# Optimization experiments

Measured on AMD Instinct MI355X. Metric: run time of the kernel, lower is better.

## Reference

```python
"""One layer of a hybrid decoder trunk with parallel head groups (Hymba-style integration).

Layer (pre-RMSNorm everywhere, Conformer macaron):
  x = x + 0.5 * SwiGLU_1(RMSNorm(x))
  h = RMSNorm(x); u = h @ W_in   (one combined projection, columns partitioned among head groups)
     group A: differential attention, 4 heads (q/k dim 128 per map, v dim 256), QK-norm, partial rotary
     group B: stick-breaking attention, 8 heads of dim 128, no positional encoding, strictly causal
  x = x + concat(groupA_out, groupB_out) @ W_out
  x = x + 0.5 * SwiGLU_2(RMSNorm(x))
  x = RMSNorm(x)   (Conformer block-final norm)
Input x: (BATCH, SEQ, D_MODEL) float32. Output: (BATCH, SEQ, D_MODEL).
"""
import math
import jax, jax.numpy as jnp
from jax import lax
import numpy as np

D_MODEL = 2048
BATCH = 8
SEQ = 2048
DEPTH = 1

MIX_WIDTH = D_MODEL
DIFF_WIDTH = MIX_WIDTH // 2
SB_WIDTH = MIX_WIDTH - DIFF_WIDTH
DIFF_HEADS = 4
DIFF_QK_DIM = DIFF_WIDTH // (2 * DIFF_HEADS)
DIFF_V_DIM = 2 * DIFF_QK_DIM
SB_HEADS = 8
SB_HEAD_DIM = SB_WIDTH // SB_HEADS
D_FF = ((8 * D_MODEL // 3 + 255) // 256) * 256
ROPE_THETA = 500000.0
ROPE_DIM = DIFF_QK_DIM // 4
Q_BLOCK = 128
EPS = 1e-5
DIFF_QK_COLS = DIFF_HEADS * DIFF_QK_DIM
DIFF_V_COLS = DIFF_HEADS * DIFF_V_DIM
IN_COLS = 4 * DIFF_QK_COLS + DIFF_V_COLS + 3 * SB_WIDTH


def _rmsnorm(x, g):
    xf = x.astype(jnp.float32)
    y = xf * lax.rsqrt(jnp.mean(xf * xf, axis=-1, keepdims=True) + EPS)
    return (y * g.astype(jnp.float32)).astype(x.dtype)


def _swiglu(x, w_gate, w_up, w_down):
    return (jax.nn.silu(x @ w_gate) * (x @ w_up)) @ w_down


def _rope_tables(seq):
    pos = jnp.arange(seq, dtype=jnp.float32)
    inv_freq = ROPE_THETA ** (-jnp.arange(0, ROPE_DIM, 2, dtype=jnp.float32) / ROPE_DIM)
    ang = pos[:, None] * inv_freq[None, :]
    return jnp.cos(ang)[None, :, None, :], jnp.sin(ang)[None, :, None, :]


def _partial_rope(x, cos, sin):
    xf = x.astype(jnp.float32)
    half = ROPE_DIM // 2
    x1, x2, rest = xf[..., :half], xf[..., half:ROPE_DIM], xf[..., ROPE_DIM:]
    out = jnp.concatenate([x1 * cos - x2 * sin, x2 * cos + x1 * sin, rest], axis=-1)
    return out.astype(x.dtype)


def _softmax_map(q, k, mask, t0, t1):
    s = jnp.einsum('bqhd,bkhd->bhqk', q[:, t0:t1], k[:, :t1]).astype(jnp.float32) * (DIFF_QK_DIM ** -0.5)
    return jax.nn.softmax(jnp.where(mask, s, -jnp.inf), axis=-1)


def _diff_attention(q1, q2, k1, k2, v, lam):
    seq = q1.shape[1]
    vf = v.astype(jnp.float32)
    outs = []
    for i in range(seq // Q_BLOCK):
        t0, t1 = i * Q_BLOCK, (i + 1) * Q_BLOCK
        mask = jnp.arange(t0, t1)[:, None] >= jnp.arange(t1)[None, :]
        w = _softmax_map(q1, k1, mask, t0, t1) - lam * _softmax_map(q2, k2, mask, t0, t1)
        outs.append(jnp.einsum('bhqk,bkhd->bqhd', w, vf[:, :t1]))
    return jnp.concatenate(outs, axis=1)


def _stick_breaking(q, k, v):
    seq = q.shape[1]
    vf = v.astype(jnp.float32)
    scale = SB_HEAD_DIM ** -0.5
    outs = []
    for i in range(seq // Q_BLOCK):
        t0, t1 = i * Q_BLOCK, (i + 1) * Q_BLOCK
        mask = jnp.arange(t0, t1)[:, None] > jnp.arange(t1)[None, :]
        z = jnp.einsum('bqhd,bkhd->bhqk', q[:, t0:t1], k[:, :t1]).astype(jnp.float32) * scale
        log_1m_beta = jnp.where(mask, jax.nn.log_sigmoid(-z), 0.0)
        tail = lax.cumsum(log_1m_beta, axis=3, reverse=True) - log_1m_beta
        a = jnp.where(mask, jnp.exp(jax.nn.log_sigmoid(z) + tail), 0.0)
        outs.append(jnp.einsum('bhqk,bkhd->bqhd', a, vf[:, :t1]))
    return jnp.concatenate(outs, axis=1)


def setup_inputs(seed: int = 0) -> dict:
    key = jax.random.key(seed)
    ks = jax.random.split(key, 24)
    f32 = jnp.float32
    nrm = lambda k, shape, s: jax.random.normal(k, shape, f32) * s
    gain = lambda k, n: 1.0 + 0.01 * jax.random.normal(k, (DEPTH, n), f32)
    return {
        "x": jax.random.normal(ks[0], (BATCH, SEQ, D_MODEL), f32),
        "ffn1_norm": gain(ks[1], D_MODEL),
        "ffn1_w_gate": nrm(ks[2], (DEPTH, D_MODEL, D_FF), D_MODEL ** -0.5),
        "ffn1_w_up": nrm(ks[3], (DEPTH, D_MODEL, D_FF), D_MODEL ** -0.5),
        "ffn1_w_down": nrm(ks[4], (DEPTH, D_FF, D_MODEL), D_FF ** -0.5),
        "mix_norm": gain(ks[5], D_MODEL),
        "w_in": nrm(ks[6], (DEPTH, D_MODEL, IN_COLS), D_MODEL ** -0.5),
        "q_norm": gain(ks[7], DIFF_QK_DIM),
        "k_norm": gain(ks[8], DIFF_QK_DIM),
        "lambda_q1": nrm(ks[9], (DEPTH, DIFF_QK_DIM), 0.1),
        "lambda_k1": nrm(ks[10], (DEPTH, DIFF_QK_DIM), 0.1),
        "lambda_q2": nrm(ks[11], (DEPTH, DIFF_QK_DIM), 0.1),
        "lambda_k2": nrm(ks[12], (DEPTH, DIFF_QK_DIM), 0.1),
        "subln": gain(ks[13], DIFF_V_DIM),
        "w_out": nrm(ks[14], (DEPTH, MIX_WIDTH, D_MODEL), MIX_WIDTH ** -0.5),
        "ffn2_norm": gain(ks[15], D_MODEL),
        "ffn2_w_gate": nrm(ks[16], (DEPTH, D_MODEL, D_FF), D_MODEL ** -0.5),
        "ffn2_w_up": nrm(ks[17], (DEPTH, D_MODEL, D_FF), D_MODEL ** -0.5),
        "ffn2_w_down": nrm(ks[18], (DEPTH, D_FF, D_MODEL), D_FF ** -0.5),
        "final_norm": gain(ks[19], D_MODEL),
    }


def reference(x, ffn1_norm, ffn1_w_gate, ffn1_w_up, ffn1_w_down, mix_norm, w_in, q_norm, k_norm,
              lambda_q1, lambda_k1, lambda_q2, lambda_k2, subln, w_out,
              ffn2_norm, ffn2_w_gate, ffn2_w_up, ffn2_w_down, final_norm):
    b, s, _ = x.shape
    cos, sin = _rope_tables(s)
    for l in range(DEPTH):
        x = x + 0.5 * _swiglu(_rmsnorm(x, ffn1_norm[l]), ffn1_w_gate[l], ffn1_w_up[l], ffn1_w_down[l])

        u = _rmsnorm(x, mix_norm[l]) @ w_in[l]
        c = np.cumsum([0, DIFF_QK_COLS, DIFF_QK_COLS, DIFF_QK_COLS, DIFF_QK_COLS,
                       DIFF_V_COLS, SB_WIDTH, SB_WIDTH, SB_WIDTH]).tolist()
        q1, q2, k1, k2, dv, sq, sk, sv = [u[..., c[i]:c[i + 1]] for i in range(8)]

        def prep(t, g):
            t = t.reshape(b, s, DIFF_HEADS, DIFF_QK_DIM)
            return _partial_rope(_rmsnorm(t, g), cos, sin)
        q1, q2 = prep(q1, q_norm[l]), prep(q2, q_norm[l])
        k1, k2 = prep(k1, k_norm[l]), prep(k2, k_norm[l])
        dv = dv.reshape(b, s, DIFF_HEADS, DIFF_V_DIM)
        lambda_init = 0.8 - 0.6 * math.exp(-0.3 * l)
        lam = (jnp.exp(jnp.sum(lambda_q1[l].astype(jnp.float32) * lambda_k1[l].astype(jnp.float32)))
               - jnp.exp(jnp.sum(lambda_q2[l].astype(jnp.float32) * lambda_k2[l].astype(jnp.float32)))
               + lambda_init)
        a_out = _diff_attention(q1, q2, k1, k2, dv, lam)
        a_out = _rmsnorm(a_out, subln[l]) * (1.0 - lambda_init)
        a_out = a_out.reshape(b, s, DIFF_WIDTH).astype(x.dtype)

        sq = sq.reshape(b, s, SB_HEADS, SB_HEAD_DIM)
        sk = sk.reshape(b, s, SB_HEADS, SB_HEAD_DIM)
        sv = sv.reshape(b, s, SB_HEADS, SB_HEAD_DIM)
        b_out = _stick_breaking(sq, sk, sv).reshape(b, s, SB_WIDTH).astype(x.dtype)

        x = x + jnp.concatenate([a_out, b_out], axis=-1) @ w_out[l]

        x = x + 0.5 * _swiglu(_rmsnorm(x, ffn2_norm[l]), ffn2_w_gate[l], ffn2_w_up[l], ffn2_w_down[l])

        x = _rmsnorm(x, final_norm[l])
    return x
```

## Files before the change

kernel.hip:

```cpp
#include <hip/hip_cooperative_groups.h>
#include <hip/hip_runtime.h>
#include <cstdio>
#include <cstdint>
namespace pg8 {
#define PG8_LAS __attribute__((address_space(3)))
typedef unsigned short bf16_t;
typedef short bf16x8 __attribute__((ext_vector_type(8)));
typedef float f32x4 __attribute__((ext_vector_type(4)));
typedef unsigned u32x4 __attribute__((ext_vector_type(4)));
constexpr int BM = 256, BK = 64, HALF = 128, HTB = HALF * BK * 2  , STAGE_BYTES = 8 * HTB, NXCD = 8, WGM = 8;

__host__ __device__ __forceinline__ int lds_byte(int r, int c) { const int st = (r >> 4) * 2 + (c >> 5), rr = r & 15, cc = c & 31, ob = rr * 64 + cc * 2; return st * 1024 + (ob ^ (((ob >> 9) & 1) << 5)); }
__host__ __device__ __forceinline__ void stage_rc(int b, int& R, int& C) { const int st = b / 1024, sb = b % 1024, swz = sb ^ (((sb >> 9) & 1) << 5); R = (st >> 1) * 16 + swz / 64; C = (st & 1) * 32 + (swz % 64) / 2; }
__host__ __device__ __forceinline__ int perm32(int rho) { const int n = rho >> 4, i = rho & 15; return 8 * (i >> 2) + 4 * n + (i & 3); }

struct Unit { int pm, pn; };
struct Gemm { const bf16_t* A; const bf16_t* Bt; int M, N, K; };

struct StaticOrder {
    int nM, nN, nwg, G, c;
    __host__ __device__ void init(int M, int N, int G_, int c_) { nM = M / BM; nN = N / BM; nwg = nM * nN; G = G_; c = c_; }
    __host__ __device__ bool next(int i, Unit& u) const {
        const long L = (long)i * G + c; if (L >= nwg) return false;
        int wgid = (int)L; { const int q = nwg / NXCD, r = nwg % NXCD, xcd = wgid % NXCD, off = wgid / NXCD; wgid = (xcd < r ? xcd * (q + 1) : r * (q + 1) + (xcd - r) * q) + off; }
// ... 12 lines not shown
    f32x2 q = t * 0.5307027145f + (-0.7265760135f); q = q * t + 0.7107068705f; q = q * t + (-0.142248368f); q = q * t + 0.127414796f; q = q * t;
    const f32x2 s = (v * v) * (-0.72134752044f);
    f32x2 e; e.x = __builtin_amdgcn_exp2f(s.x); e.y = __builtin_amdgcn_exp2f(s.y);
    const f32x2 m = v * (q * e), r = v - m;
    f32x2 o; o.x = v.x < 0.f ? m.x : r.x; o.y = v.y < 0.f ? m.y : r.y; return o;
}

template <int ACT  > struct EpiBf16 {
    static constexpr bool PERM = true, AFTER_DRAIN = false; static_assert(ACT == 0 || ACT == 1, "EpiBf16: ACT is 0 (none) or 1 (gelu_pk)");
    bf16_t* O; int ldc; const float* bias; int split_cols; size_t split_stride; float scale0;
    __device__ __forceinline__ void operator()(const f32x4 (&acc)[2][2][4][2], const Unit& u, int wr, int wc, int fr, int fq) const {
        const int row0 = u.pm * BM + wr * 64 + fr; int colt = u.pn * BM; bf16_t* base = O;
        float sc = 1.f; if (split_cols) { const int t = colt / split_cols; base += (size_t)t * split_stride; colt -= t * split_cols; if (t == 0) sc = scale0; }
        const int col0 = colt + wc * 32 + 8 * fq, bcol0 = u.pn * BM + wc * 32 + 8 * fq;
        f32x4 bv[2][2];
#pragma unroll
        for (int bj = 0; bj < 2; ++bj)
#pragma unroll
            for (int n = 0; n < 2; ++n) bv[bj][n] = bias ? *(const f32x4*)(bias + bcol0 + bj * HALF + 4 * n) : (f32x4){0.f, 0.f, 0.f, 0.f};
#pragma unroll
        for (int ai = 0; ai < 2; ++ai)
#pragma unroll
            for (int m = 0; m < 4; ++m) { bf16_t* rowp = base + (size_t)(row0 + ai * HALF + m * 16) * ldc + col0;
#pragma unroll
                for (int bj = 0; bj < 2; ++bj) { f32x4 v0 = acc[ai][bj][m][0] + bv[bj][0], v1 = acc[ai][bj][m][1] + bv[bj][1];
                    if (ACT == 1) { f32x2 a = gelu_pk((f32x2){v0[0], v0[1]}), b = gelu_pk((f32x2){v0[2], v0[3]}), c = gelu_pk((f32x2){v1[0], v1[1]}), d = gelu_pk((f32x2){v1[2], v1[3]});
                        v0 = (f32x4){a.x, a.y, b.x, b.y}; v1 = (f32x4){c.x, c.y, d.x, d.y}; }
                    v0 = v0 * sc; v1 = v1 * sc; u32x4 w; w.x = cvt_pk_bf16(v0[0], v0[1]); w.y = cvt_pk_bf16(v0[2], v0[3]); w.z = cvt_pk_bf16(v1[0], v1[1]); w.w = cvt_pk_bf16(v1[2], v1[3]);
                    *(u32x4*)(rowp + bj * HALF) = w; } }
    }
};

template <class Epi, class Sched, bool ALIGN_EPI = false, bool SP2 = false>
__device__ __forceinline__ void gemm_phase(PG8_LAS unsigned char* lds, const Gemm g, const Sched& S, const Epi& E, int wid0) {
    int tid_ = wid0 * 64 + (int)__builtin_amdgcn_mbcnt_hi(~0u, __builtin_amdgcn_mbcnt_lo(~0u, 0u)); asm volatile("" : "+v"(tid_));
    const int tid = tid_, wid = __builtin_amdgcn_readfirstlane(tid >> 6), lane = tid & 63, wr = wid >> 2, wc = wid & 3, fr = lane & 15, fq = lane >> 4;
    const int K = g.K, nt = K / BK;
    unsigned voffA[2], voffB[2];
#pragma unroll
    for (int i = 0; i < 2; ++i) { int R, C; stage_rc(tid * 16 + i * 8192, R, C); const int Rb = Epi::PERM ? ((R & ~31) + perm32(R & 31)) : R;
        voffA[i] = (unsigned)(R * K + C) * 2u; voffB[i] = (unsigned)(Rb * K + C) * 2u; }
    const size_t kstep = (size_t)(BK * 2);
    const size_t hstep = (size_t)HALF * K * 2;
    const size_t tstep = 2 * hstep;
    const unsigned ldsw = (unsigned)wid * 1024u;
    const int aoff = lds_byte(wr * 64 + fr, fq * 8), boff = lds_byte(wc * 32 + fr, fq * 8);
#define PG8_SA(b, h) (((b) * 2 + (h)) * HTB)
#define PG8_SB(b, h) ((4 + (b) * 2 + (h)) * HTB)
#define PG8_STAGE(bufoff, gbase, voff) do { _Pragma("unroll") for (int _i = 0; _i < 2; ++_i) \
        __builtin_amdgcn_global_load_lds((const unsigned*)((const char*)(gbase) + (voff)[_i]), (PG8_LAS unsigned*)(lds + (bufoff) + ldsw + _i * 8192), 16, 0, 0); } while (0)
#define PG8_LDA(dst, b, h) do { _Pragma("unroll") for (int m = 0; m < 4; ++m) _Pragma("unroll") for (int k = 0; k < 2; ++k) dst[m][k] = *(const PG8_LAS bf16x8*)(lds + PG8_SA(b, h) + aoff + m * 2048 + k * 1024); } while (0)
#define PG8_LDB(dst, b, h) do { _Pragma("unroll") for (int n = 0; n < 2; ++n) _Pragma("unroll") for (int k = 0; k < 2; ++k) dst[n][k] = *(const PG8_LAS bf16x8*)(lds + PG8_SB(b, h) + boff + n * 2048 + k * 1024); } while (0)
#define PG8_MMA(ai, bj, At, Bt) do { __builtin_amdgcn_s_setprio(1); _Pragma("unroll") for (int m = 0; m < 4; ++m) _Pragma("unroll") for (int n = 0; n < 2; ++n) _Pragma("unroll") for (int k = 0; k < 2; ++k) \
        acc[ai][bj][m][n] = __builtin_amdgcn_mfma_f32_16x16x32_bf16(Bt[n][k], At[m][k], acc[ai][bj][m][n], 0, 0, 0); __builtin_amdgcn_s_setprio(0); } while (0)
#define PG8_WAIT_V(n) asm volatile("s_waitcnt vmcnt(" #n ")" ::: "memory")
#define PG8_WAIT_L(n) asm volatile("s_waitcnt lgkmcnt(" #n ")" ::: "memory")
#define PG8_BAR __builtin_amdgcn_s_barrier()
#define PG8_SCHED __builtin_amdgcn_sched_barrier(0)
    Unit cur, nxt; int ui = 0;
    if (!S.next(0, cur)) return;
    f32x4 acc[2][2][4][2];
#pragma unroll
    for (int a = 0; a < 2; ++a)
#pragma unroll
        for (int b = 0; b < 2; ++b)
#pragma unroll
            for (int m = 0; m < 4; ++m)
// ... 53 lines not shown
            }
        }
        if constexpr (ALIGN_EPI) { if (wr == 0) PG8_BAR; }
        if constexpr (!Epi::AFTER_DRAIN) { E(acc, cur, wr, wc, fr, fq); S.done(cur); }
        if (!has_next) break;
#pragma unroll
        for (int a = 0; a < 2; ++a)
#pragma unroll
            for (int b = 0; b < 2; ++b)
#pragma unroll
                for (int m = 0; m < 4; ++m)
#pragma unroll
                    for (int n = 0; n < 2; ++n) acc[a][b][m][n] = (f32x4){0.f, 0.f, 0.f, 0.f};
        cur = nxt; cA = nA; cB = nB; ++ui;
        if constexpr (ALIGN_EPI) { if (wr == 1) PG8_BAR; }
    }
    PG8_WAIT_V(0);
    if constexpr (!ALIGN_EPI) { if (wr == 0) PG8_BAR; }
    PG8_BAR;
    if constexpr (Epi::AFTER_DRAIN) { E.fused(acc, cur, wr, wc, fr, fq, lds, wid, lane); S.done(cur); }
#undef PG8_SA
#undef PG8_SB
#undef PG8_STAGE
#undef PG8_LDA
#undef PG8_LDB
#undef PG8_MMA
#undef PG8_WAIT_V
#undef PG8_WAIT_L
#undef PG8_BAR
#undef PG8_SCHED
}
}
namespace pg8 {
struct EpiSwiGLU {
    static constexpr bool PERM = true, AFTER_DRAIN = false;
    bf16_t* O; int ldc;
    __device__ __forceinline__ void operator()(const f32x4 (&acc)[2][2][4][2], const Unit& u, int wr, int wc, int fr, int fq) const {
        const int row0 = u.pm * BM + wr * 64 + fr; const int col0 = u.pn * HALF + wc * 32 + 8 * fq;
#pragma unroll
        for (int ai = 0; ai < 2; ++ai)
#pragma unroll
            for (int m = 0; m < 4; ++m) { bf16_t* rowp = O + (size_t)(row0 + ai * HALF + m * 16) * ldc + col0;
                float hv[8];
#pragma unroll
                for (int n = 0; n < 2; ++n)
#pragma unroll
                    for (int e = 0; e < 4; ++e) { const float g = acc[ai][0][m][n][e], up = acc[ai][1][m][n][e];
                        const float ex = __builtin_amdgcn_exp2f(-g * 1.4426950408889634f);
                        hv[n * 4 + e] = g * __builtin_amdgcn_rcpf(1.0f + ex) * up; }
                u32x4 w; w.x = cvt_pk_bf16(hv[0], hv[1]); w.y = cvt_pk_bf16(hv[2], hv[3]); w.z = cvt_pk_bf16(hv[4], hv[5]); w.w = cvt_pk_bf16(hv[6], hv[7]);
                *(u32x4*)rowp = w; }
    }
};
struct EpiResid {
    static constexpr bool PERM = false, AFTER_DRAIN = false;
    const float* base; float* out; int ldc; float alpha;
    __device__ __forceinline__ void operator()(const f32x4 (&acc)[2][2][4][2], const Unit& u, int wr, int wc, int fr, int fq) const {
        const int col0 = u.pn * BM + wc * 32 + 4 * fq;
#pragma unroll
        for (int ai = 0; ai < 2; ++ai) {
            f32x4 bs[4][2][2];
#pragma unroll
            for (int m = 0; m < 4; ++m) { const size_t ro = (size_t)(u.pm * BM + ai * HALF + wr * 64 + m * 16 + fr) * ldc + col0;
#pragma unroll
                for (int bj = 0; bj < 2; ++bj)
#pragma unroll
                    for (int n = 0; n < 2; ++n) bs[m][bj][n] = *(const f32x4*)(base + ro + bj * HALF + n * 16); }
            asm volatile("" ::: "memory");
#pragma unroll
            for (int m = 0; m < 4; ++m) { const size_t ro = (size_t)(u.pm * BM + ai * HALF + wr * 64 + m * 16 + fr) * ldc + col0;
#pragma unroll
                for (int bj = 0; bj < 2; ++bj)
#pragma unroll
                    for (int n = 0; n < 2; ++n) *(f32x4*)(out + ro + bj * HALF + n * 16) = bs[m][bj][n] + acc[ai][bj][m][n] * alpha; }
            asm volatile("" ::: "memory");
        }
    }
};
}

namespace cg = cooperative_groups;
#define LAS __attribute__((address_space(3)))
#define DI __device__ __forceinline__
typedef unsigned short bf16_t;
typedef short bf16x8 __attribute__((ext_vector_type(8)));
typedef short s16x4 __attribute__((ext_vector_type(4)));
typedef float f32x4 __attribute__((ext_vector_type(4)));
typedef float f32x2 __attribute__((ext_vector_type(2)));
typedef float f32x16 __attribute__((ext_vector_type(16)));
typedef unsigned u32x4 __attribute__((ext_vector_type(4)));
typedef unsigned u32x2 __attribute__((ext_vector_type(2)));
typedef __bf16 bf16x2_t __attribute__((ext_vector_type(2)));

constexpr int BATCH = 8, SEQ = 2048, DM = 2048, DFF = 5632, INC = 6144, M = BATCH * SEQ;
constexpr float EPS = 1e-5f;
constexpr float LOG2E = 1.4426950408889634f;
constexpr float QSCALE = 0.08838834764831845f * LOG2E;
constexpr int NWAVES = 8, NTHREADS = 512;

constexpr size_t MiB = 1u << 20;
constexpr size_t WS_CTL = 0;
constexpr size_t WS_WGU1 = 1 * MiB, WS_WD1 = 45 * MiB, WS_WIN = 67 * MiB, WS_WOUT = 91 * MiB, WS_WGU2 = 99 * MiB, WS_WD2 = 143 * MiB;
constexpr size_t WS_XN = 166 * MiB;
constexpr size_t WS_BIG = 230 * MiB;
constexpr size_t WS_END = 422 * MiB;
constexpr int RING_BYTES = 131072, MISC_OFF = RING_BYTES, LDS_BYTES = RING_BYTES + 256;

DI unsigned cvtpk(float lo, float hi) { f32x2 v = {lo, hi}; bf16x2_t b = __builtin_convertvector(v, bf16x2_t); return __builtin_bit_cast(unsigned, b); }
DI float bf2f(unsigned short s) { return __uint_as_float((unsigned)s << 16); }
DI float shx(float v, int o, int lane) { return __int_as_float(__builtin_amdgcn_ds_bpermute((lane ^ o) << 2, __float_as_int(v))); }
DI float swap32(float v, int h) { auto rr = __builtin_amdgcn_permlane32_swap(__float_as_uint(v), __float_as_uint(v), false, false); return __uint_as_float(h ? rr[0] : rr[1]); }
DI float wave_sum(float v, int lane) {
#pragma unroll
    for (int o = 1; o < 64; o <<= 1) v += shx(v, o, lane);
    return v;
}
DI void block_sync() { asm volatile("s_waitcnt vmcnt(0) lgkmcnt(0)" ::: "memory"); __builtin_amdgcn_s_barrier(); asm volatile("" ::: "memory"); }

DI void transpose_item(const float* __restrict__ W, int K, int N, bf16_t* __restrict__ WT, int mode, int slo, int shi, float scale, LAS float* scr, int item, int lane) {
    asm volatile("" : "+v"(lane));
    const int nblk = N / 32, kb = item / nblk, nb = item % nblk, k0 = 64 * kb, n0 = 32 * nb;
#pragma unroll 8
    for (int i = 0; i < 32; ++i) { const int kk = 2 * i + (lane >> 5); scr[kk * 33 + (lane & 31)] = W[(size_t)(k0 + kk) * N + n0 + (lane & 31)]; }
    asm volatile("s_waitcnt lgkmcnt(0)" ::: "memory");
    const int c = lane & 7;
    const float sc = (n0 >= slo && n0 < shi) ? scale : 1.0f;
    const int rbase = mode == 0 ? n0 : ((n0 >> 7) * 256 + (n0 & 127) + (mode == 2 ? 128 : 0));
#pragma unroll
    for (int j = 0; j < 4; ++j) { const int n = (lane >> 3) + 8 * j; const LAS float* s = scr + (8 * c) * 33 + n;
        u32x4 o; o.x = cvtpk(s[0 * 33] * sc, s[1 * 33] * sc); o.y = cvtpk(s[2 * 33] * sc, s[3 * 33] * sc); o.z = cvtpk(s[4 * 33] * sc, s[5 * 33] * sc); o.w = cvtpk(s[6 * 33] * sc, s[7 * 33] * sc);
        *(u32x4*)(WT + (size_t)(rbase + n) * K + k0 + 8 * c) = o; }
    asm volatile("s_waitcnt lgkmcnt(0)" ::: "memory");
}

template <bool F32OUT> DI void rms_rows(const float* src, const float* __restrict__ gain, bf16_t* dstb, float* dstf, int gw, int NGW, int lane) {
    asm volatile("" : "+v"(lane));
    for (int m = gw; m < M; m += NGW) {
        const f32x4* xr = (const f32x4*)(src + (size_t)m * DM) + lane;
        f32x4 v[8]; float s = 0.f;
#pragma unroll
        for (int j = 0; j < 8; ++j) { v[j] = xr[64 * j]; s += (v[j].x * v[j].x + v[j].y * v[j].y) + (v[j].z * v[j].z + v[j].w * v[j].w); }
        const float rstd = 1.0f / sqrtf(wave_sum(s, lane) * (1.0f / DM) + EPS);
#pragma unroll
        for (int j = 0; j < 8; ++j) { const f32x4 g = ((const f32x4*)gain)[lane + 64 * j]; const f32x4 y = v[j] * rstd * g;
            if (F32OUT) ((f32x4*)(dstf + (size_t)m * DM))[lane + 64 * j] = y;
            else { u32x2 w; w.x = cvtpk(y.x, y.y); w.y = cvtpk(y.z, y.w); ((u32x2*)(dstb + (size_t)m * DM))[lane + 64 * j] = w; } }
    }
}

DI void qknorm_rows(bf16_t* U, const float* __restrict__ qn, const float* __restrict__ kn, int gw, int NGW, int lane) {
    asm volatile("" : "+v"(lane));
    const int cw = lane & 15;
    for (int m = gw; m < M; m += NGW) {
        const int pos = m & (SEQ - 1);
        float cs[8], sn[8];
        if (cw < 4) {
#pragma unroll
            for (int e = 0; e < 8; ++e) { const int fi = 8 * (cw & 1) + e;
                const float invf = exp2f(-(float)fi * (18.931568569324174f / 16.0f));
                const float ang = (float)pos * invf;
                double rv = (double)ang * 0.15915494309189535; rv -= __builtin_rint(rv); const float fr = (float)rv;
                cs[e] = __builtin_amdgcn_cosf(fr); sn[e] = __builtin_amdgcn_sinf(fr); }
        } else {
#pragma unroll
            for (int e = 0; e < 8; ++e) { cs[e] = 1.f; sn[e] = 0.f; }
        }
        bf16_t* urow = U + (size_t)m * INC;
        u32x4 raws[4];
#pragma unroll
        for (int j = 0; j < 4; ++j) raws[j] = ((const u32x4*)urow)[lane + 64 * j];
#pragma unroll
        for (int j = 0; j < 4; ++j) {
            const u32x4 raw = raws[j];
            float v[8];
#pragma unroll
            for (int e = 0; e < 4; ++e) { v[2 * e] = __uint_as_float(raw[e] << 16); v[2 * e + 1] = __uint_as_float(raw[e] & 0xffff0000u); }
            float ss = 0.f;
#pragma unroll
            for (int e = 0; e < 8; ++e) ss += v[e] * v[e];
// ... 217 lines not shown
    const float ltot = lrun + swap32(lrun, h);
    LAS float* comb = (LAS float*)(lds + (pi * 2 + dh) * 16384) + lane;
    LAS float* ssb = (LAS float*)(lds + 65536);
    if (map == 1) {
        const float sc = lam / ltot;
#pragma unroll
        for (int d = 0; d < 4; ++d)
#pragma unroll
            for (int i = 0; i < 16; ++i) comb[(d * 16 + i) * 64] = o[d][i] * sc;
    }
    block_sync();
    if (map == 0) {
        const float sc = 1.0f / ltot; float ss = 0.f;
#pragma unroll
        for (int d = 0; d < 4; ++d)
#pragma unroll
            for (int i = 0; i < 16; ++i) { const float v = o[d][i] * sc - comb[(d * 16 + i) * 64]; o[d][i] = v; ss += v * v; }
        ss += swap32(ss, h);
        if (h == 0) ssb[(pi * 2 + dh) * 32 + r] = ss;
    }
    block_sync();
    if (map == 0) {
        const float ss = ssb[(pi * 2) * 32 + r] + ssb[(pi * 2 + 1) * 32 + r];
        const float rstd = 0.8f / sqrtf(ss * (1.0f / 256.0f) + EPS);
        bf16_t* orow = AO + (rowbase + q0w + r) * DM + hd * 256 + dh * 128 + 4 * h;
        const float* gp = subln + dh * 128 + 4 * h;
#pragma unroll
        for (int d = 0; d < 4; ++d)
#pragma unroll
            for (int g = 0; g < 4; ++g) { const f32x4 gv = *(const f32x4*)(gp + 32 * d + 8 * g);
                u32x2 w; w.x = cvtpk(o[d][4 * g] * rstd * gv.x, o[d][4 * g + 1] * rstd * gv.y); w.y = cvtpk(o[d][4 * g + 2] * rstd * gv.z, o[d][4 * g + 3] * rstd * gv.w);
                *(u32x2*)(orow + 32 * d + 8 * g) = w; }
    }
    asm volatile("s_waitcnt lgkmcnt(0)" ::: "memory"); __builtin_amdgcn_s_barrier(); asm volatile("" ::: "memory");
}

template <bool MASKED> DI void sb_weights(f32x16& x, float& base, int kbase  , int qg, int h) {
    float L[16];
#pragma unroll
    for (int i = 0; i < 16; ++i) { const float z = x[i]; const float e = __builtin_amdgcn_exp2f(-fabsf(z));
        float l2 = -(fmaxf(z, 0.f) + __builtin_amdgcn_logf(1.0f + e));
        if (MASKED) { const int kg = kbase + crow(i, h); if (!(kg < qg)) l2 = 0.f; }
        L[i] = l2; if ((i & 7) == 7) __builtin_amdgcn_sched_barrier(0); }
    float T[4], To[4];
#pragma unroll
    for (int g = 0; g < 4; ++g) { L[4 * g + 2] += L[4 * g + 3]; L[4 * g + 1] += L[4 * g + 2]; L[4 * g] += L[4 * g + 1]; T[g] = L[4 * g]; To[g] = swap32(T[g], h); }
    float off[4]; float suf = 0.f;
#pragma unroll
    for (int g = 3; g >= 0; --g) { off[g] = suf + (h == 0 ? To[g] : 0.f); suf += T[g] + To[g]; }
#pragma unroll
    for (int i = 0; i < 16; ++i) { const float c = L[i] + off[i >> 2] + base; float a = __builtin_amdgcn_exp2f(x[i] + c);
        if (MASKED) { const int kg = kbase + crow(i, h); if (!(kg < qg)) a = 0.f; }
        x[i] = a; if ((i & 7) == 7) __builtin_amdgcn_sched_barrier(0); }
    base += suf;
}
constexpr float SB_CUT = 48.0f;
DI void sb_unit(int bh, int qb, const bf16_t* __restrict__ U, bf16_t* __restrict__ AO, LAS unsigned char* lds, int wid, int lane) {
    asm volatile("" : "+v"(lane));
    const int b = bh >> 3, hd = bh & 7, r = lane & 31, h = lane >> 5;
    const int q0w = qb * 256 + 32 * wid;
    const size_t rowbase = (size_t)b * SEQ;
    LAS unsigned char* qimg = lds + (wid < 4 ? 32768 + wid * 8192 : 98304 + (wid - 4) * 8192);
    { const bf16_t* Qp = U + (rowbase + q0w) * ULD + 3072 + hd * 128;
#pragma unroll
      for (int t = 0; t < 8; ++t) { const int Rr = 4 * t + (lane >> 4), cp = lane & 15; glds16(Qp + (size_t)Rr * ULD + ((cp ^ (Rr & 15)) << 3), qimg + t * 1024); } }
    const bf16_t* Kg = U + rowbase * ULD + 4096 + hd * 128;
    const bf16_t* Vg = U + rowbase * ULD + 5120 + hd * 128;
// ... 97 lines not shown
            const unsigned tg = og / nx;
            if (og + 1u == (tg + 1u) * nx) xb_add(&bar[XB_TOPGEN], 1u);
            else XB_SPIN(xb_ld(&bar[XB_TOPGEN]) == tg, bar);
            __builtin_amdgcn_fence(__ATOMIC_ACQUIRE, "agent");
            xb_add(&bar[XB_XGEN(b.x)], 1u);
            asm volatile("s_waitcnt vmcnt(0)" ::: "memory");
        } else {
            XB_SPIN(xb_ld(&bar[XB_XGEN(b.x)]) == gen, bar);
            __builtin_amdgcn_fence(__ATOMIC_ACQUIRE, "agent");
            asm volatile("s_waitcnt vmcnt(0)" ::: "memory");
        }
    }
    __syncthreads();
}

struct Args { const float* in[20]; float* out; unsigned char* ws; };
enum { I_X = 0, I_N1, I_G1, I_U1, I_D1, I_NM, I_WIN, I_QN, I_KN, I_LQ1, I_LK1, I_LQ2, I_LK2, I_SUBLN, I_WOUT, I_N2, I_G2, I_U2, I_D2, I_NF };

__global__ void __launch_bounds__(NTHREADS, 2) fwd_megakernel(Args a) {
    extern __shared__ __attribute__((aligned(16))) unsigned char lds_raw[];
    LAS unsigned char* lds = (LAS unsigned char*)lds_raw;
    cg::grid_group grid = cg::this_grid();
    { volatile LAS unsigned* st0 = (volatile LAS unsigned*)(lds + MISC_OFF + 128); if (threadIdx.x == 0) { st0[0] = 0u; st0[1] = 0u; } __syncthreads(); }
    if (blockIdx.x == 0) for (int i = threadIdx.x; i < 16384; i += NTHREADS) ((unsigned*)(a.ws + WS_CTL))[i] = 0u;
#define GRID_BAR() xcd_barrier(xbar)
    const int G = gridDim.x, NGW = G * NWAVES;
    const int wid0 = __builtin_amdgcn_readfirstlane((int)threadIdx.x >> 6);
#define PHASE_IDS int lane = (int)__builtin_amdgcn_mbcnt_hi(~0u, __builtin_amdgcn_mbcnt_lo(~0u, 0u)); asm volatile("" : "+v"(lane)); const int wid = wid0, tid = wid * 64 + lane, gw = blockIdx.x * NWAVES + wid; (void)gw; (void)tid;
    unsigned char* ws = a.ws;
    unsigned* ctl = (unsigned*)(ws + WS_CTL);
    bf16_t* Wgu1 = (bf16_t*)(ws + WS_WGU1); bf16_t* Wd1 = (bf16_t*)(ws + WS_WD1); bf16_t* Win = (bf16_t*)(ws + WS_WIN); bf16_t* Wout = (bf16_t*)(ws + WS_WOUT);
    bf16_t* Wgu2 = (bf16_t*)(ws + WS_WGU2); bf16_t* Wd2 = (bf16_t*)(ws + WS_WD2);
    bf16_t* XN = (bf16_t*)(ws + WS_XN); bf16_t* BIG = (bf16_t*)(ws + WS_BIG);
    float* X = a.out;

    {
        PHASE_IDS
        LAS float* scr = (LAS float*)(lds + wid * 16384);
        constexpr int I_FF = (DM / 64) * (DFF / 32), I_DN = (DFF / 64) * (DM / 32), I_IN = (DM / 64) * (INC / 32), I_OUT = (DM / 64) * (DM / 32);
        constexpr int NITEMS = 4 * I_FF + 2 * I_DN + I_IN + I_OUT;
        for (int it = gw; it < NITEMS; it += NGW) {
            int r = it;
            if (r < I_FF) { transpose_item(a.in[I_G1], DM, DFF, Wgu1, 1, 0, 0, 1.f, scr, r, lane); continue; } r -= I_FF;
            if (r < I_FF) { transpose_item(a.in[I_U1], DM, DFF, Wgu1, 2, 0, 0, 1.f, scr, r, lane); continue; } r -= I_FF;
            if (r < I_DN) { transpose_item(a.in[I_D1], DFF, DM, Wd1, 0, 0, 0, 1.f, scr, r, lane); continue; } r -= I_DN;
            if (r < I_IN) { transpose_item(a.in[I_WIN], DM, INC, Win, 0, 3072, 4096, QSCALE, scr, r, lane); continue; } r -= I_IN;
            if (r < I_OUT) { transpose_item(a.in[I_WOUT], DM, DM, Wout, 0, 0, 0, 1.f, scr, r, lane); continue; } r -= I_OUT;
            if (r < I_FF) { transpose_item(a.in[I_G2], DM, DFF, Wgu2, 1, 0, 0, 1.f, scr, r, lane); continue; } r -= I_FF;
            if (r < I_FF) { transpose_item(a.in[I_U2], DM, DFF, Wgu2, 2, 0, 0, 1.f, scr, r, lane); continue; } r -= I_FF;
            transpose_item(a.in[I_D2], DFF, DM, Wd2, 0, 0, 0, 1.f, scr, r, lane);
        }
        rms_rows<false>(a.in[I_X], a.in[I_N1], XN, nullptr, gw, NGW, lane);
    }
    grid.sync();
    const XcdBarrier xbar = xcd_barrier_post((unsigned*)(a.ws + WS_CTL) + 4096, (volatile LAS unsigned*)(lds + MISC_OFF + 128));
    { pg8::Gemm g{XN, Wgu1, M, 2 * DFF, DM}; pg8::StaticOrder S; S.init(M, 2 * DFF, G, (int)blockIdx.x); pg8::EpiSwiGLU E{BIG, DFF};
      pg8::gemm_phase<pg8::EpiSwiGLU, pg8::StaticOrder, true, true>(lds, g, S, E, wid0); }
    GRID_BAR();
    { pg8::Gemm g{BIG, Wd1, M, DM, DFF}; pg8::StaticOrder S; S.init(M, DM, G, (int)blockIdx.x); pg8::EpiResid E{a.in[I_X], X, DM, 0.5f};
      pg8::gemm_phase<pg8::EpiResid, pg8::StaticOrder, true, true>(lds, g, S, E, wid0); }
    GRID_BAR();
    { PHASE_IDS rms_rows<false>(X, a.in[I_NM], XN, nullptr, gw, NGW, lane); }
    GRID_BAR();
    { pg8::Gemm g{XN, Win, M, INC, DM}; pg8::StaticOrder S; S.init(M, INC, G, (int)blockIdx.x); pg8::EpiBf16<0> E{BIG, INC, nullptr, 0, 0, 1.f};
      pg8::gemm_phase<pg8::EpiBf16<0>, pg8::StaticOrder, true, true>(lds, g, S, E, wid0); }
    GRID_BAR();
    { PHASE_IDS qknorm_rows(BIG, a.in[I_QN], a.in[I_KN], gw, NGW, lane); }
    GRID_BAR();
    {
        PHASE_IDS
        float lam;
        { const float p1 = a.in[I_LQ1][lane] * a.in[I_LK1][lane] + a.in[I_LQ1][lane + 64] * a.in[I_LK1][lane + 64];
          const float p2 = a.in[I_LQ2][lane] * a.in[I_LK2][lane] + a.in[I_LQ2][lane + 64] * a.in[I_LK2][lane + 64];
          lam = expf(wave_sum(p1, lane)) - expf(wave_sum(p2, lane)) + 0.2f; }
        volatile LAS int* sh = (volatile LAS int*)(lds + MISC_OFF);
        const int myx = (int)(__builtin_amdgcn_s_getreg((3 << 11) | 20) & 7u);
        for (int k = 0; k < 8; ++k) {
            const int qx = (myx + k) & 7; unsigned* cnt = ctl + 64 * (1 + qx);
            if (k == 1) { if (tid < 8) sh[8 + tid] = (int)__hip_atomic_load(ctl + 64 * (1 + tid), __ATOMIC_RELAXED, __HIP_MEMORY_SCOPE_AGENT); block_sync(); }
            if (k > 0 && sh[8 + qx] >= 128) continue;
            for (;;) {
                if (tid == 0) sh[0] = (int)atomicAdd(cnt, 1u);
                block_sync();
                const int idx = sh[0];
                block_sync();
                if (idx >= 128) break;
#ifndef NO_DIFF
                if (idx < 64) { const int sl = idx & 31, dbh = qx * 4 + 2 * (idx >> 5) + (sl >> 4), qi = sl & 15;
                    for (int rep = 0; rep < 2; ++rep) att::diff_unit(dbh, rep ? 31 - qi : qi, BIG, XN, a.in[I_SUBLN], lam, lds, wid, lane); }
#endif
#ifndef NO_SB
                if (idx >= 64) att::sb_unit(qx * 8 + ((idx - 64) >> 3), 7 - ((idx - 64) & 7), BIG, XN, lds, wid, lane);
#endif
            }
        }
    }
    GRID_BAR();
    { pg8::Gemm g{XN, Wout, M, DM, DM}; pg8::StaticOrder S; S.init(M, DM, G, (int)blockIdx.x); pg8::EpiResid E{X, X, DM, 1.0f};
      pg8::gemm_phase<pg8::EpiResid, pg8::StaticOrder, true, true>(lds, g, S, E, wid0); }
    GRID_BAR();
    { PHASE_IDS rms_rows<false>(X, a.in[I_N2], XN, nullptr, gw, NGW, lane); }
    GRID_BAR();
    { pg8::Gemm g{XN, Wgu2, M, 2 * DFF, DM}; pg8::StaticOrder S; S.init(M, 2 * DFF, G, (int)blockIdx.x); pg8::EpiSwiGLU E{BIG, DFF};
      pg8::gemm_phase<pg8::EpiSwiGLU, pg8::StaticOrder, true, true>(lds, g, S, E, wid0); }
    GRID_BAR();
    { pg8::Gemm g{BIG, Wd2, M, DM, DFF}; pg8::StaticOrder S; S.init(M, DM, G, (int)blockIdx.x); pg8::EpiResid E{X, X, DM, 0.5f};
      pg8::gemm_phase<pg8::EpiResid, pg8::StaticOrder, true, true>(lds, g, S, E, wid0); }
    GRID_BAR();
    { PHASE_IDS rms_rows<true>(X, a.in[I_NF], nullptr, X, gw, NGW, lane); }
}

extern "C" void kernel_launch(void* const* d_in, const int* in_sizes, int n_in, void* d_out, int out_size, void* d_ws, size_t ws_size, hipStream_t stream) {
    static int grid = 0;
    if (grid == 0) {
        if (n_in != 20 || out_size != M * DM || ws_size < WS_END) { fprintf(stderr, "kernel_launch: unexpected problem (n_in %d out %d ws %zu)\n", n_in, out_size, ws_size); grid = -1; return; }
        int dev = 0, cus = 0, per_cu = 0;
        (void)hipGetDevice(&dev); (void)hipDeviceGetAttribute(&cus, hipDeviceAttributeMultiprocessorCount, dev);
        (void)hipFuncSetAttribute((const void*)fwd_megakernel, hipFuncAttributeMaxDynamicSharedMemorySize, LDS_BYTES);
        (void)hipOccupancyMaxActiveBlocksPerMultiprocessor(&per_cu, (const void*)fwd_megakernel, NTHREADS, LDS_BYTES);
        if (per_cu < 1) { fprintf(stderr, "kernel_launch: occupancy query says %d blocks per CU\n", per_cu); per_cu = 1; }
        grid = cus * 1;
        (void)hipGetLastError();
    }
    if (grid < 0) return;
    Args a{};
    for (int i = 0; i < 20; ++i) a.in[i] = (const float*)d_in[i];
    a.out = (float*)d_out; a.ws = (unsigned char*)d_ws;
    void* args[] = {&a};
    hipError_t e = hipLaunchCooperativeKernel((const void*)fwd_megakernel, dim3(grid), dim3(NTHREADS), args, LDS_BYTES, stream);
    if (e != hipSuccess) fprintf(stderr, "cooperative launch failed: %s (grid %d)\n", hipGetErrorString(e), grid);
}
```

Measured before the change: 2.767 ms.

## Fuse RMSNorms into GEMM epilogues via row sum-of-squares and folded gains

Removes the standalone RMSNorm passes before the in-projection and FFN2 and the final norm pass. Residual epilogues now write the bf16 residual stream and emit partial sums of squares per row. Later GEMMs read the un-normalized bf16 input, rebuild per-row reciprocal RMS into LDS, and scale their accumulators. Norm gains are folded into the transposed weights. This cuts grid barriers and fp32 residual traffic, at the cost of keeping the residual in bf16, which changes rounding.

```diff
diff --git a/kernel.hip b/kernel.hip
--- a/kernel.hip
+++ b/kernel.hip
@@ -68,7 +68,7 @@
 };
 
 template <class Epi, class Sched, bool ALIGN_EPI = false, bool SP2 = false>
-__device__ __forceinline__ void gemm_phase(PG8_LAS unsigned char* lds, const Gemm g, const Sched& S, const Epi& E, int wid0) {
+__device__ __forceinline__ void gemm_phase(PG8_LAS unsigned char* lds, const Gemm g, const Sched S, const Epi E, int wid0) {
     int tid_ = wid0 * 64 + (int)__builtin_amdgcn_mbcnt_hi(~0u, __builtin_amdgcn_mbcnt_lo(~0u, 0u)); asm volatile("" : "+v"(tid_));
     const int tid = tid_, wid = __builtin_amdgcn_readfirstlane(tid >> 6), lane = tid & 63, wr = wid >> 2, wc = wid & 3, fr = lane & 15, fq = lane >> 4;
     const int K = g.K, nt = K / BK;
@@ -188,47 +188,82 @@
 }
 }
 namespace pg8 {
-struct EpiSwiGLU {
+constexpr int RS_LDS_OFF = 131072 + 1024;
+__device__ __forceinline__ float bflo(unsigned w) { return __uint_as_float(w << 16); }
+__device__ __forceinline__ float bfhi(unsigned w) { return __uint_as_float(w & 0xffff0000u); }
+template <bool HAS_RS> struct EpiSwiGLU {
     static constexpr bool PERM = true, AFTER_DRAIN = false;
-    bf16_t* O; int ldc;
+    bf16_t* O; int ldc; PG8_LAS const float* rsl;
     __device__ __forceinline__ void operator()(const f32x4 (&acc)[2][2][4][2], const Unit& u, int wr, int wc, int fr, int fq) const {
         const int row0 = u.pm * BM + wr * 64 + fr; const int col0 = u.pn * HALF + wc * 32 + 8 * fq;
+        float rsv[2][4];
 #pragma unroll
         for (int ai = 0; ai < 2; ++ai)
 #pragma unroll
-            for (int m = 0; m < 4; ++m) { bf16_t* rowp = O + (size_t)(row0 + ai * HALF + m * 16) * ldc + col0;
+            for (int m = 0; m < 4; ++m) rsv[ai][m] = HAS_RS ? rsl[(u.pm & 7) * 256 + wr * 64 + ai * HALF + m * 16 + fr] : 1.0f;
+#pragma unroll
+        for (int ai = 0; ai < 2; ++ai)
+#pragma unroll
+            for (int m = 0; m < 4; ++m) { bf16_t* rowp = O + (size_t)(row0 + ai * HALF + m * 16) * ldc + col0; const float rs = rsv[ai][m];
                 float hv[8];
 #pragma unroll
                 for (int n = 0; n < 2; ++n)
 #pragma unroll
-                    for (int e = 0; e < 4; ++e) { const float g = acc[ai][0][m][n][e], up = acc[ai][1][m][n][e];
+                    for (int e = 0; e < 4; ++e) { const float g = acc[ai][0][m][n][e] * rs, up = acc[ai][1][m][n][e] * rs;
                         const float ex = __builtin_amdgcn_exp2f(-g * 1.4426950408889634f);
                         hv[n * 4 + e] = g * __builtin_amdgcn_rcpf(1.0f + ex) * up; }
                 u32x4 w; w.x = cvt_pk_bf16(hv[0], hv[1]); w.y = cvt_pk_bf16(hv[2], hv[3]); w.z = cvt_pk_bf16(hv[4], hv[5]); w.w = cvt_pk_bf16(hv[6], hv[7]);
                 *(u32x4*)rowp = w; }
     }
 };
-struct EpiResid {
-    static constexpr bool PERM = false, AFTER_DRAIN = false;
-    const float* base; float* out; int ldc; float alpha;
+struct EpiBf16Rs {
+    static constexpr bool PERM = true, AFTER_DRAIN = false;
+    bf16_t* O; int ldc; PG8_LAS const float* rsl;
     __device__ __forceinline__ void operator()(const f32x4 (&acc)[2][2][4][2], const Unit& u, int wr, int wc, int fr, int fq) const {
-        const int col0 = u.pn * BM + wc * 32 + 4 * fq;
+        const int row0 = u.pm * BM + wr * 64 + fr; const int col0 = u.pn * BM + wc * 32 + 8 * fq;
+        float rsv[2][4];
+#pragma unroll
+        for (int ai = 0; ai < 2; ++ai)
+#pragma unroll
+            for (int m = 0; m < 4; ++m) rsv[ai][m] = rsl[(u.pm & 7) * 256 + wr * 64 + ai * HALF + m * 16 + fr];
+#pragma unroll
+        for (int ai = 0; ai < 2; ++ai)
+#pragma unroll
+            for (int m = 0; m < 4; ++m) { bf16_t* rowp = O + (size_t)(row0 + ai * HALF + m * 16) * ldc + col0; const float rs = rsv[ai][m];
+#pragma unroll
+                for (int bj = 0; bj < 2; ++bj) { const f32x4 v0 = acc[ai][bj][m][0] * rs, v1 = acc[ai][bj][m][1] * rs;
+                    u32x4 w; w.x = cvt_pk_bf16(v0[0], v0[1]); w.y = cvt_pk_bf16(v0[2], v0[3]); w.z = cvt_pk_bf16(v1[0], v1[1]); w.w = cvt_pk_bf16(v1[2], v1[3]);
+                    *(u32x4*)(rowp + bj * HALF) = w; } }
+    }
+};
+template <bool BASE_BF16, int ALPHA_X2, size_t SS_OFF> struct EpiResidB {
+    static constexpr bool PERM = true, AFTER_DRAIN = false;
+    const void* base; bf16_t* out; int ldc; unsigned char* wsb;
+    __device__ __forceinline__ void operator()(const f32x4 (&acc)[2][2][4][2], const Unit& u, int wr, int wc, int fr, int fq) const {
+        const int row0 = u.pm * BM + wr * 64 + fr; const int col0 = u.pn * BM + wc * 32 + 8 * fq; const int lane = fr + 16 * fq; constexpr float alpha = 0.5f * ALPHA_X2;
+        float* ssp = (float*)(wsb + SS_OFF);
 #pragma unroll
         for (int ai = 0; ai < 2; ++ai) {
-            f32x4 bs[4][2][2];
-#pragma unroll
-            for (int m = 0; m < 4; ++m) { const size_t ro = (size_t)(u.pm * BM + ai * HALF + wr * 64 + m * 16 + fr) * ldc + col0;
-#pragma unroll
-                for (int bj = 0; bj < 2; ++bj)
-#pragma unroll
-                    for (int n = 0; n < 2; ++n) bs[m][bj][n] = *(const f32x4*)(base + ro + bj * HALF + n * 16); }
+            u32x4 bb[4][2]; f32x4 bf[4][2][2];
+#pragma unroll
+            for (int m = 0; m < 4; ++m) { const size_t ro = (size_t)(row0 + ai * HALF + m * 16) * ldc + col0;
+#pragma unroll
+                for (int bj = 0; bj < 2; ++bj) {
+                    if (BASE_BF16) bb[m][bj] = *(const u32x4*)((const bf16_t*)base + ro + bj * HALF);
+                    else { bf[m][bj][0] = *(const f32x4*)((const float*)base + ro + bj * HALF); bf[m][bj][1] = *(const f32x4*)((const float*)base + ro + bj * HALF + 4); } } }
             asm volatile("" ::: "memory");
 #pragma unroll
-            for (int m = 0; m < 4; ++m) { const size_t ro = (size_t)(u.pm * BM + ai * HALF + wr * 64 + m * 16 + fr) * ldc + col0;
-#pragma unroll
-                for (int bj = 0; bj < 2; ++bj)
-#pragma unroll
-                    for (int n = 0; n < 2; ++n) *(f32x4*)(out + ro + bj * HALF + n * 16) = bs[m][bj][n] + acc[ai][bj][m][n] * alpha; }
+            for (int m = 0; m < 4; ++m) { const int row = row0 + ai * HALF + m * 16; const size_t ro = (size_t)row * ldc + col0; float sq = 0.f;
+#pragma unroll
+                for (int bj = 0; bj < 2; ++bj) { f32x4 b0, b1;
+                    if (BASE_BF16) { const u32x4 w = bb[m][bj]; b0 = (f32x4){bflo(w.x), bfhi(w.x), bflo(w.y), bfhi(w.y)}; b1 = (f32x4){bflo(w.z), bfhi(w.z), bflo(w.w), bfhi(w.w)}; }
+                    else { b0 = bf[m][bj][0]; b1 = bf[m][bj][1]; }
+                    const f32x4 v0 = b0 + acc[ai][bj][m][0] * alpha, v1 = b1 + acc[ai][bj][m][1] * alpha;
+                    sq += ((v0[0] * v0[0] + v0[1] * v0[1]) + (v0[2] * v0[2] + v0[3] * v0[3])) + ((v1[0] * v1[0] + v1[1] * v1[1]) + (v1[2] * v1[2] + v1[3] * v1[3]));
+                    u32x4 o; o.x = cvt_pk_bf16(v0[0], v0[1]); o.y = cvt_pk_bf16(v0[2], v0[3]); o.z = cvt_pk_bf16(v1[0], v1[1]); o.w = cvt_pk_bf16(v1[2], v1[3]);
+                    *(u32x4*)(out + ro + bj * HALF) = o; }
+                sq += __int_as_float(__builtin_amdgcn_ds_bpermute((lane ^ 16) << 2, __float_as_int(sq))); sq += __int_as_float(__builtin_amdgcn_ds_bpermute((lane ^ 32) << 2, __float_as_int(sq)));
+                if (fq == 0) ssp[(size_t)row * 32 + u.pn * 4 + wc] = sq; }
             asm volatile("" ::: "memory");
         }
     }
@@ -259,8 +294,9 @@
 constexpr size_t WS_WGU1 = 1 * MiB, WS_WD1 = 45 * MiB, WS_WIN = 67 * MiB, WS_WOUT = 91 * MiB, WS_WGU2 = 99 * MiB, WS_WD2 = 143 * MiB;
 constexpr size_t WS_XN = 166 * MiB;
 constexpr size_t WS_BIG = 230 * MiB;
-constexpr size_t WS_END = 422 * MiB;
-constexpr int RING_BYTES = 131072, MISC_OFF = RING_BYTES, LDS_BYTES = RING_BYTES + 256;
+constexpr size_t WS_SSP = 422 * MiB;
+constexpr size_t WS_END = 428 * MiB;
+constexpr int RING_BYTES = 131072, MISC_OFF = RING_BYTES, LDS_BYTES = RING_BYTES + 1024 + 8192;
 
 DI unsigned cvtpk(float lo, float hi) { f32x2 v = {lo, hi}; bf16x2_t b = __builtin_convertvector(v, bf16x2_t); return __builtin_bit_cast(unsigned, b); }
 DI float bf2f(unsigned short s) { return __uint_as_float((unsigned)s << 16); }
@@ -273,11 +309,14 @@
 }
 DI void block_sync() { asm volatile("s_waitcnt vmcnt(0) lgkmcnt(0)" ::: "memory"); __builtin_amdgcn_s_barrier(); asm volatile("" ::: "memory"); }
 
-DI void transpose_item(const float* __restrict__ W, int K, int N, bf16_t* __restrict__ WT, int mode, int slo, int shi, float scale, LAS float* scr, int item, int lane) {
+template <bool HAS_GAIN> DI void transpose_item(const float* __restrict__ W, int K, int N, bf16_t* __restrict__ WT, int mode, int slo, int shi, float scale, const float* __restrict__ kgain, LAS float* scr, int item, int lane) {
     asm volatile("" : "+v"(lane));
     const int nblk = N / 32, kb = item / nblk, nb = item % nblk, k0 = 64 * kb, n0 = 32 * nb;
+    float gvec = 1.0f; if (HAS_GAIN) gvec = kgain[k0 + lane];
 #pragma unroll 8
-    for (int i = 0; i < 32; ++i) { const int kk = 2 * i + (lane >> 5); scr[kk * 33 + (lane & 31)] = W[(size_t)(k0 + kk) * N + n0 + (lane & 31)]; }
+    for (int i = 0; i < 32; ++i) { const int kk = 2 * i + (lane >> 5); float wv = W[(size_t)(k0 + kk) * N + n0 + (lane & 31)];
+        if (HAS_GAIN) { const float g0 = __uint_as_float(__builtin_amdgcn_readlane(__float_as_uint(gvec), 2 * i)), g1 = __uint_as_float(__builtin_amdgcn_readlane(__float_as_uint(gvec), 2 * i + 1)); wv *= (lane >> 5) ? g1 : g0; }
+        scr[kk * 33 + (lane & 31)] = wv; }
     asm volatile("s_waitcnt lgkmcnt(0)" ::: "memory");
     const int c = lane & 7;
     const float sc = (n0 >= slo && n0 < shi) ? scale : 1.0f;
@@ -301,6 +340,32 @@
         for (int j = 0; j < 8; ++j) { const f32x4 g = ((const f32x4*)gain)[lane + 64 * j]; const f32x4 y = v[j] * rstd * g;
             if (F32OUT) ((f32x4*)(dstf + (size_t)m * DM))[lane + 64 * j] = y;
             else { u32x2 w; w.x = cvtpk(y.x, y.y); w.y = cvtpk(y.z, y.w); ((u32x2*)(dstb + (size_t)m * DM))[lane + 64 * j] = w; } }
+    }
+}
+
+DI void build_rs(LAS float* rsl, const float* __restrict__ ssp, int fm, int wid, int lane) {
+    asm volatile("" : "+v"(lane));
+#pragma unroll 2
+    for (int k = 0; k < 8; ++k) { const int rl = wid * 32 + (lane >> 1); const f32x4* p = (const f32x4*)(ssp + ((size_t)(fm + k) * 256 + rl) * 32 + (lane & 1) * 16);
+        const f32x4 a = p[0], b = p[1], c = p[2], d = p[3]; float sm = ((a.x + a.y) + (a.z + a.w)) + ((b.x + b.y) + (b.z + b.w)) + ((c.x + c.y) + (c.z + c.w)) + ((d.x + d.y) + (d.z + d.w));
+        sm += shx(sm, 1, lane);
+        if ((lane & 1) == 0) rsl[k * 256 + rl] = 1.0f / sqrtf(sm * (1.0f / DM) + EPS); }
+    block_sync();
+}
+DI void final_rows(float* __restrict__ out, const bf16_t* __restrict__ xb, const float* __restrict__ ssp, const float* __restrict__ gain, int gw, int NGW, int lane) {
+    asm volatile("" : "+v"(lane));
+    for (int m = gw; m < M; m += NGW) {
+        const u32x4* xr = (const u32x4*)(xb + (size_t)m * DM) + lane;
+        u32x4 raw[4];
+#pragma unroll
+        for (int j = 0; j < 4; ++j) raw[j] = xr[64 * j];
+        const float rstd = 1.0f / sqrtf(wave_sum(lane < 32 ? ssp[(size_t)m * 32 + lane] : 0.f, lane) * (1.0f / DM) + EPS);
+        f32x4* orow = (f32x4*)(out + (size_t)m * DM);
+#pragma unroll
+        for (int j = 0; j < 4; ++j) { const int c8 = lane + 64 * j; const f32x4 g0 = ((const f32x4*)gain)[2 * c8], g1 = ((const f32x4*)gain)[2 * c8 + 1]; const u32x4 w = raw[j];
+            f32x4 y0 = {__uint_as_float(w.x << 16), __uint_as_float(w.x & 0xffff0000u), __uint_as_float(w.y << 16), __uint_as_float(w.y & 0xffff0000u)};
+            f32x4 y1 = {__uint_as_float(w.z << 16), __uint_as_float(w.z & 0xffff0000u), __uint_as_float(w.w << 16), __uint_as_float(w.w & 0xffff0000u)};
+            orow[2 * c8] = y0 * rstd * g0; orow[2 * c8 + 1] = y1 * rstd * g1; }
     }
 }
 
@@ -584,7 +649,7 @@
                 u32x2 w; w.x = cvtpk(o[d][4 * g] * rstd * gv.x, o[d][4 * g + 1] * rstd * gv.y); w.y = cvtpk(o[d][4 * g + 2] * rstd * gv.z, o[d][4 * g + 3] * rstd * gv.w);
                 *(u32x2*)(orow + 32 * d + 8 * g) = w; }
     }
-    asm volatile("s_waitcnt lgkmcnt(0)" ::: "memory"); __builtin_amdgcn_s_barrier(); asm volatile("" ::: "memory");
+    block_sync();
 }
 
 template <bool MASKED> DI void sb_weights(f32x16& x, float& base, int kbase  , int qg, int h) {
@@ -748,6 +813,8 @@
     bf16_t* Wgu1 = (bf16_t*)(ws + WS_WGU1); bf16_t* Wd1 = (bf16_t*)(ws + WS_WD1); bf16_t* Win = (bf16_t*)(ws + WS_WIN); bf16_t* Wout = (bf16_t*)(ws + WS_WOUT);
     bf16_t* Wgu2 = (bf16_t*)(ws + WS_WGU2); bf16_t* Wd2 = (bf16_t*)(ws + WS_WD2);
     bf16_t* XN = (bf16_t*)(ws + WS_XN); bf16_t* BIG = (bf16_t*)(ws + WS_BIG);
+    bf16_t* X1B = (bf16_t*)a.out; bf16_t* X2B = (bf16_t*)a.out + (size_t)M * DM;
+    float* SSP = (float*)(ws + WS_SSP); LAS float* rsl = (LAS float*)(lds + pg8::RS_LDS_OFF);
     float* X = a.out;
 
     {
@@ -757,29 +824,28 @@
         constexpr int NITEMS = 4 * I_FF + 2 * I_DN + I_IN + I_OUT;
         for (int it = gw; it < NITEMS; it += NGW) {
             int r = it;
-            if (r < I_FF) { transpose_item(a.in[I_G1], DM, DFF, Wgu1, 1, 0, 0, 1.f, scr, r, lane); continue; } r -= I_FF;
-            if (r < I_FF) { transpose_item(a.in[I_U1], DM, DFF, Wgu1, 2, 0, 0, 1.f, scr, r, lane); continue; } r -= I_FF;
-            if (r < I_DN) { transpose_item(a.in[I_D1], DFF, DM, Wd1, 0, 0, 0, 1.f, scr, r, lane); continue; } r -= I_DN;
-            if (r < I_IN) { transpose_item(a.in[I_WIN], DM, INC, Win, 0, 3072, 4096, QSCALE, scr, r, lane); continue; } r -= I_IN;
-            if (r < I_OUT) { transpose_item(a.in[I_WOUT], DM, DM, Wout, 0, 0, 0, 1.f, scr, r, lane); continue; } r -= I_OUT;
-            if (r < I_FF) { transpose_item(a.in[I_G2], DM, DFF, Wgu2, 1, 0, 0, 1.f, scr, r, lane); continue; } r -= I_FF;
-            if (r < I_FF) { transpose_item(a.in[I_U2], DM, DFF, Wgu2, 2, 0, 0, 1.f, scr, r, lane); continue; } r -= I_FF;
-            transpose_item(a.in[I_D2], DFF, DM, Wd2, 0, 0, 0, 1.f, scr, r, lane);
+            if (r < I_FF) { transpose_item<false>(a.in[I_G1], DM, DFF, Wgu1, 1, 0, 0, 1.f, nullptr, scr, r, lane); continue; } r -= I_FF;
+            if (r < I_FF) { transpose_item<false>(a.in[I_U1], DM, DFF, Wgu1, 2, 0, 0, 1.f, nullptr, scr, r, lane); continue; } r -= I_FF;
+            if (r < I_DN) { transpose_item<false>(a.in[I_D1], DFF, DM, Wd1, 0, 0, 0, 1.f, nullptr, scr, r, lane); continue; } r -= I_DN;
+            if (r < I_IN) { transpose_item<true>(a.in[I_WIN], DM, INC, Win, 0, 3072, 4096, QSCALE, a.in[I_NM], scr, r, lane); continue; } r -= I_IN;
+            if (r < I_OUT) { transpose_item<false>(a.in[I_WOUT], DM, DM, Wout, 0, 0, 0, 1.f, nullptr, scr, r, lane); continue; } r -= I_OUT;
+            if (r < I_FF) { transpose_item<true>(a.in[I_G2], DM, DFF, Wgu2, 1, 0, 0, 1.f, a.in[I_N2], scr, r, lane); continue; } r -= I_FF;
+            if (r < I_FF) { transpose_item<true>(a.in[I_U2], DM, DFF, Wgu2, 2, 0, 0, 1.f, a.in[I_N2], scr, r, lane); continue; } r -= I_FF;
+            transpose_item<false>(a.in[I_D2], DFF, DM, Wd2, 0, 0, 0, 1.f, nullptr, scr, r, lane);
         }
         rms_rows<false>(a.in[I_X], a.in[I_N1], XN, nullptr, gw, NGW, lane);
     }
     grid.sync();
     const XcdBarrier xbar = xcd_barrier_post((unsigned*)(a.ws + WS_CTL) + 4096, (volatile LAS unsigned*)(lds + MISC_OFF + 128));
-    { pg8::Gemm g{XN, Wgu1, M, 2 * DFF, DM}; pg8::StaticOrder S; S.init(M, 2 * DFF, G, (int)blockIdx.x); pg8::EpiSwiGLU E{BIG, DFF};
-      pg8::gemm_phase<pg8::EpiSwiGLU, pg8::StaticOrder, true, true>(lds, g, S, E, wid0); }
+    { pg8::Gemm g{XN, Wgu1, M, 2 * DFF, DM}; pg8::StaticOrder S; S.init(M, 2 * DFF, G, (int)blockIdx.x); pg8::EpiSwiGLU<false> E{BIG, DFF, rsl};
+      pg8::gemm_phase<pg8::EpiSwiGLU<false>, pg8::StaticOrder, true, true>(lds, g, S, E, wid0); }
     GRID_BAR();
-    { pg8::Gemm g{BIG, Wd1, M, DM, DFF}; pg8::StaticOrder S; S.init(M, DM, G, (int)blockIdx.x); pg8::EpiResid E{a.in[I_X], X, DM, 0.5f};
-      pg8::gemm_phase<pg8::EpiResid, pg8::StaticOrder, true, true>(lds, g, S, E, wid0); }
+    { pg8::Gemm g{BIG, Wd1, M, DM, DFF}; pg8::StaticOrder S; S.init(M, DM, G, (int)blockIdx.x); typedef pg8::EpiResidB<false, 1, WS_SSP> Epi2; Epi2 E{a.in[I_X], X1B, DM, ws};
+      pg8::gemm_phase<Epi2, pg8::StaticOrder, true, true>(lds, g, S, E, wid0); }
     GRID_BAR();
-    { PHASE_IDS rms_rows<false>(X, a.in[I_NM], XN, nullptr, gw, NGW, lane); }
-    GRID_BAR();
-    { pg8::Gemm g{XN, Win, M, INC, DM}; pg8::StaticOrder S; S.init(M, INC, G, (int)blockIdx.x); pg8::EpiBf16<0> E{BIG, INC, nullptr, 0, 0, 1.f};
-      pg8::gemm_phase<pg8::EpiBf16<0>, pg8::StaticOrder, true, true>(lds, g, S, E, wid0); }
+    { pg8::Gemm g{X1B, Win, M, INC, DM}; pg8::StaticOrder S; S.init(M, INC, G, (int)blockIdx.x); pg8::EpiBf16Rs E{BIG, INC, rsl};
+      { PHASE_IDS pg8::Unit u0; if (S.next(0, u0)) build_rs(rsl, SSP, u0.pm & ~7, wid, lane); else block_sync(); }
+      pg8::gemm_phase<pg8::EpiBf16Rs, pg8::StaticOrder, true, true>(lds, g, S, E, wid0); }
     GRID_BAR();
     { PHASE_IDS qknorm_rows(BIG, a.in[I_QN], a.in[I_KN], gw, NGW, lane); }
     GRID_BAR();
@@ -812,18 +878,17 @@
         }
     }
     GRID_BAR();
-    { pg8::Gemm g{XN, Wout, M, DM, DM}; pg8::StaticOrder S; S.init(M, DM, G, (int)blockIdx.x); pg8::EpiResid E{X, X, DM, 1.0f};
-      pg8::gemm_phase<pg8::EpiResid, pg8::StaticOrder, true, true>(lds, g, S, E, wid0); }
+    { pg8::Gemm g{XN, Wout, M, DM, DM}; pg8::StaticOrder S; S.init(M, DM, G, (int)blockIdx.x); typedef pg8::EpiResidB<true, 2, WS_SSP + 2 * MiB> Epi4; Epi4 E{X1B, X2B, DM, ws};
+      pg8::gemm_phase<Epi4, pg8::StaticOrder, true, true>(lds, g, S, E, wid0); }
     GRID_BAR();
-    { PHASE_IDS rms_rows<false>(X, a.in[I_N2], XN, nullptr, gw, NGW, lane); }
+    { pg8::Gemm g{X2B, Wgu2, M, 2 * DFF, DM}; pg8::StaticOrder S; S.init(M, 2 * DFF, G, (int)blockIdx.x); pg8::EpiSwiGLU<true> E{BIG, DFF, rsl};
+      { PHASE_IDS pg8::Unit u0; if (S.next(0, u0)) build_rs(rsl, SSP + (size_t)M * 32, u0.pm & ~7, wid, lane); else block_sync(); }
+      pg8::gemm_phase<pg8::EpiSwiGLU<true>, pg8::StaticOrder, true, true>(lds, g, S, E, wid0); }
     GRID_BAR();
-    { pg8::Gemm g{XN, Wgu2, M, 2 * DFF, DM}; pg8::StaticOrder S; S.init(M, 2 * DFF, G, (int)blockIdx.x); pg8::EpiSwiGLU E{BIG, DFF};
-      pg8::gemm_phase<pg8::EpiSwiGLU, pg8::StaticOrder, true, true>(lds, g, S, E, wid0); }
+    { pg8::Gemm g{BIG, Wd2, M, DM, DFF}; pg8::StaticOrder S; S.init(M, DM, G, (int)blockIdx.x); typedef pg8::EpiResidB<true, 1, WS_SSP + 4 * MiB> Epi6; Epi6 E{X2B, XN, DM, ws};
+      pg8::gemm_phase<Epi6, pg8::StaticOrder, true, true>(lds, g, S, E, wid0); }
     GRID_BAR();
-    { pg8::Gemm g{BIG, Wd2, M, DM, DFF}; pg8::StaticOrder S; S.init(M, DM, G, (int)blockIdx.x); pg8::EpiResid E{X, X, DM, 0.5f};
-      pg8::gemm_phase<pg8::EpiResid, pg8::StaticOrder, true, true>(lds, g, S, E, wid0); }
-    GRID_BAR();
-    { PHASE_IDS rms_rows<true>(X, a.in[I_NF], nullptr, X, gw, NGW, lane); }
+    { PHASE_IDS final_rows(X, XN, SSP + (size_t)M * 64, a.in[I_NF], gw, NGW, lane); }
 }
 
 extern "C" void kernel_launch(void* const* d_in, const int* in_sizes, int n_in, void* d_out, int out_size, void* d_ws, size_t ws_size, hipStream_t stream) {
```

Result: faster. 2.675 ms (-3.3%).
